# Kernel tuning notes

Measured on AMD Instinct MI355X. Metric: run time of the kernel, lower is better.

The kernel has to match this reference:

```python
"""One layer of a bidirectional hybrid encoder trunk applied to two request groups with shared weights.

Layer (post-norm, DeepNorm):
  proj = x @ w_in  -> [MLA q-latent | MLA kv-latent | MLA rotary key | Hyena (x1, x2, v) | branch gates]
  A = Hyena order-2 bidirectional gated long convolution (FFT), projected to D_MODEL
  B = multi-head latent attention (low-rank q/kv, decoupled rotary key), bidirectional, projected to D_MODEL
  x = LayerNorm(alpha*x + (sigmoid(g_A)*A + sigmoid(g_B)*B) @ w_out)
  x = LayerNorm(alpha*x + ConvGatedMLP(x))
Inputs : x_prompt (BATCH, SEQ, D_MODEL), x_sample (DEC_BATCH, DEC_SEQ, D_MODEL), weights with leading DEPTH axis.
Outputs: (y_prompt (BATCH, SEQ, D_MODEL), y_sample (DEC_BATCH, DEC_SEQ, D_MODEL)).
"""
import math
import jax, jax.numpy as jnp
from jax import lax

D_MODEL = 1024
BATCH = 4
SEQ = 4096
DEPTH = 1
DEC_BATCH = 2
DEC_SEQ = 16384

MLA_HEADS = 8
QK_NOPE = 128
QK_ROPE = 64
V_HEAD = 128
Q_LORA = 384
KV_LORA = 256
ROPE_BASE = 10000.0
Q_BLOCK = 128
HY_WIDTH = 1024
HY_ORDER = 2
HY_DIRS = 2
FILT_BANDS = 16
FILT_EMB = 1 + 2 * FILT_BANDS
FILT_HID = 64
FILT_OUT_SCALE = 0.005
DECAY_FAST = 0.3
DECAY_SLOW = 1.5
DECAY_TARGET = 1e-2
DECAY_SHIFT = 0.05
MAX_DECAY = math.log(DECAY_TARGET) / DECAY_FAST
MIN_DECAY = math.log(DECAY_TARGET) / DECAY_SLOW
D_FF = 2816
IN_Q = Q_LORA
IN_KV = KV_LORA
IN_KR = QK_ROPE
IN_HY = 3 * HY_WIDTH
IN_GATE = 2 * D_MODEL
IN_COLS = IN_Q + IN_KV + IN_KR + IN_HY + IN_GATE
IN_SPLITS = (IN_Q, IN_Q + IN_KV, IN_Q + IN_KV + IN_KR, IN_Q + IN_KV + IN_KR + IN_HY)
DN_ALPHA = (2.0 * DEPTH) ** 0.25
DN_BETA = (8.0 * DEPTH) ** -0.25
LN_EPS = 1e-5
RMS_EPS = 1e-6


def layer_norm(x, g, b):
    xf = x.astype(jnp.float32)
    mu = jnp.mean(xf, axis=-1, keepdims=True)
    xc = xf - mu
    var = jnp.mean(xc * xc, axis=-1, keepdims=True)
    return (xc * lax.rsqrt(var + LN_EPS) * g.astype(jnp.float32) + b.astype(jnp.float32)).astype(x.dtype)


def rms_norm(x, g):
    xf = x.astype(jnp.float32)
    ms = jnp.mean(xf * xf, axis=-1, keepdims=True)
    return (xf * lax.rsqrt(ms + RMS_EPS) * g.astype(jnp.float32)).astype(x.dtype)


def dwconv3(u, w, b):
    up = jnp.pad(u, ((0, 0), (1, 1), (0, 0)))
    return up[:, :-2] * w[0] + up[:, 1:-1] * w[1] + up[:, 2:] * w[2] + b


def rope_tables(L):
    pos = jnp.arange(L, dtype=jnp.float32)
    inv = ROPE_BASE ** (-jnp.arange(0, QK_ROPE, 2, dtype=jnp.float32) / QK_ROPE)
    ang = pos[:, None] * inv[None, :]
    return jnp.cos(ang), jnp.sin(ang)


def apply_rope(x, cos, sin):
    x1, x2 = jnp.split(x, 2, axis=-1)
    return jnp.concatenate([x1 * cos - x2 * sin, x1 * sin + x2 * cos], axis=-1)


def mla_branch(c_q, c_kv, k_r, q_norm_g, w_uq, kv_norm_g, w_ukv, w_o_mla):
    B, L, _ = c_q.shape
    q = (rms_norm(c_q, q_norm_g) @ w_uq).reshape(B, L, MLA_HEADS, QK_NOPE + QK_ROPE)
    kv = (rms_norm(c_kv, kv_norm_g) @ w_ukv).reshape(B, L, MLA_HEADS, QK_NOPE + V_HEAD)
    q_nope, q_rope = q[..., :QK_NOPE], q[..., QK_NOPE:]
    k_nope, v = kv[..., :QK_NOPE], kv[..., QK_NOPE:]
    cos, sin = rope_tables(L)
    q_rope = apply_rope(q_rope, cos[None, :, None, :], sin[None, :, None, :])
    k_rope = apply_rope(k_r, cos[None], sin[None])
    scale = (QK_NOPE + QK_ROPE) ** -0.5
    nblk = L // Q_BLOCK
    qn_b = q_nope.reshape(B, nblk, Q_BLOCK, MLA_HEADS, QK_NOPE).transpose(1, 0, 2, 3, 4)
    qr_b = q_rope.reshape(B, nblk, Q_BLOCK, MLA_HEADS, QK_ROPE).transpose(1, 0, 2, 3, 4)

    def attend(blk):
        qn, qr = blk
        s = (jnp.einsum('bqhd,bkhd->bhqk', qn, k_nope).astype(jnp.float32)
             + jnp.einsum('bqhr,bkr->bhqk', qr, k_rope).astype(jnp.float32)) * scale
        p = jax.nn.softmax(s, axis=-1).astype(v.dtype)
        return jnp.einsum('bhqk,bkhd->bqhd', p, v)

    o = lax.map(attend, (qn_b, qr_b))
    o = o.transpose(1, 0, 2, 3, 4).reshape(B, L, MLA_HEADS * V_HEAD)
    return o @ w_o_mla


def hyena_filters(L, filt_w1, filt_b1, filt_freq, filt_w2, filt_b2, filt_w3):
    f32 = jnp.float32
    pos = jnp.arange(L, dtype=f32)
    t = pos / max(L - 1, 1)
    bands = jnp.linspace(1e-4, FILT_BANDS - 1, FILT_BANDS, dtype=f32)
    ang = (2.0 * math.pi * pos / L)[:, None] * bands[None, :]
    z = jnp.concatenate([t[:, None], jnp.cos(ang), -jnp.sin(ang)], axis=-1)
    freq = filt_freq.astype(f32)
    h = jnp.sin(freq * (z @ filt_w1.astype(f32) + filt_b1.astype(f32)))
    h = jnp.sin(freq * (h @ filt_w2.astype(f32) + filt_b2.astype(f32)))
    h = h @ filt_w3.astype(f32)
    deltas = jnp.abs(jnp.linspace(MIN_DECAY, MAX_DECAY, HY_WIDTH, dtype=f32))
    window = jnp.exp(-t[:, None] * deltas[None, :]) + DECAY_SHIFT
    return h.reshape(L, HY_DIRS, HY_ORDER, HY_WIDTH) * window[:, None, None, :]


def long_conv(v, h_fwd, h_bwd, skip):
    L, C = h_fwd.shape
    k = jnp.concatenate([h_fwd, jnp.zeros((1, C), jnp.float32), h_bwd[:0:-1]], axis=0)
    vf = jnp.fft.rfft(v, n=2 * L, axis=1)
    kf = jnp.fft.rfft(k, axis=0)
    y = jnp.fft.irfft(vf * kf[None], n=2 * L, axis=1)[:, :L]
    return y + v * skip.astype(jnp.float32)


def hyena_branch(u, short_w, short_b, filt_w1, filt_b1, filt_freq, filt_w2, filt_b2, filt_w3, hy_skip, w_o_hy):
    L = u.shape[1]
    u = dwconv3(u, short_w, short_b)
    x1, x2, v = jnp.split(u, 3, axis=-1)
    h = hyena_filters(L, filt_w1, filt_b1, filt_freq, filt_w2, filt_b2, filt_w3)
    z = v.astype(jnp.float32)
    for n, gate in enumerate((x1, x2)):
        z = gate.astype(jnp.float32) * long_conv(z, h[:, 0, n], h[:, 1, n], hy_skip[n])
    return z.astype(u.dtype) @ w_o_hy


def encoder_layer(x, w_in, short_w, short_b, q_norm_g, w_uq, kv_norm_g, w_ukv, w_o_mla,
                  filt_w1, filt_b1, filt_freq, filt_w2, filt_b2, filt_w3, hy_skip, w_o_hy,
                  w_out, ln1_g, ln1_b, w_ffn_up, dw_w, dw_b, w_ffn_down, ln2_g, ln2_b):
    proj = x @ w_in
    c_q, c_kv, k_r, u_hy, g = jnp.split(proj, IN_SPLITS, axis=-1)
    o_mla = mla_branch(c_q, c_kv, k_r, q_norm_g, w_uq, kv_norm_g, w_ukv, w_o_mla)
    o_hy = hyena_branch(u_hy, short_w, short_b, filt_w1, filt_b1, filt_freq, filt_w2, filt_b2,
                        filt_w3, hy_skip, w_o_hy)
    g_hy, g_mla = jnp.split(g, 2, axis=-1)
    merged = jax.nn.sigmoid(g_hy) * o_hy + jax.nn.sigmoid(g_mla) * o_mla
    x = layer_norm(DN_ALPHA * x + merged @ w_out, ln1_g, ln1_b)
    a, b = jnp.split(x @ w_ffn_up, 2, axis=-1)
    hmid = jax.nn.gelu(dwconv3(a, dw_w, dw_b), approximate=False) * b
    return layer_norm(DN_ALPHA * x + hmid @ w_ffn_down, ln2_g, ln2_b)


def setup_inputs(seed: int = 0) -> dict:
    key = jax.random.key(seed)
    ks = jax.random.split(key, 32)

    def nrm(k, shape, scale):
        return jax.random.normal(k, shape, jnp.float32) * scale

    def gain(k, shape):
        return 1.0 + nrm(k, shape, 0.02)

    Dp = DEPTH
    return {
        "x_prompt": nrm(ks[0], (BATCH, SEQ, D_MODEL), 1.0),
        "x_sample": nrm(ks[1], (DEC_BATCH, DEC_SEQ, D_MODEL), 1.0),
        "w_in": nrm(ks[2], (Dp, D_MODEL, IN_COLS), D_MODEL ** -0.5),
        "short_w": nrm(ks[3], (Dp, 3, IN_HY), 3 ** -0.5),
        "short_b": nrm(ks[4], (Dp, IN_HY), 0.02),
        "q_norm_g": gain(ks[5], (Dp, Q_LORA)),
        "w_uq": nrm(ks[6], (Dp, Q_LORA, MLA_HEADS * (QK_NOPE + QK_ROPE)), Q_LORA ** -0.5),
        "kv_norm_g": gain(ks[7], (Dp, KV_LORA)),
        "w_ukv": nrm(ks[8], (Dp, KV_LORA, MLA_HEADS * (QK_NOPE + V_HEAD)), KV_LORA ** -0.5),
        "w_o_mla": nrm(ks[9], (Dp, MLA_HEADS * V_HEAD, D_MODEL), (MLA_HEADS * V_HEAD) ** -0.5),
        "filt_w1": nrm(ks[10], (Dp, FILT_EMB, FILT_HID), FILT_EMB ** -0.5),
        "filt_b1": nrm(ks[11], (Dp, FILT_HID), 0.1),
        "filt_freq": gain(ks[12], (Dp, FILT_HID)),
        "filt_w2": nrm(ks[13], (Dp, FILT_HID, FILT_HID), FILT_HID ** -0.5),
        "filt_b2": nrm(ks[14], (Dp, FILT_HID), 0.1),
        "filt_w3": nrm(ks[15], (Dp, FILT_HID, HY_DIRS * HY_ORDER * HY_WIDTH), FILT_OUT_SCALE),
        "hy_skip": nrm(ks[16], (Dp, HY_ORDER, HY_WIDTH), 0.5),
        "w_o_hy": nrm(ks[17], (Dp, HY_WIDTH, D_MODEL), HY_WIDTH ** -0.5),
        "w_out": nrm(ks[18], (Dp, D_MODEL, D_MODEL), D_MODEL ** -0.5 * DN_BETA),
        "ln1_g": gain(ks[19], (Dp, D_MODEL)),
        "ln1_b": nrm(ks[20], (Dp, D_MODEL), 0.02),
        "w_ffn_up": nrm(ks[21], (Dp, D_MODEL, 2 * D_FF), D_MODEL ** -0.5),
        "dw_w": nrm(ks[22], (Dp, 3, D_FF), 3 ** -0.5),
        "dw_b": nrm(ks[23], (Dp, D_FF), 0.02),
        "w_ffn_down": nrm(ks[24], (Dp, D_FF, D_MODEL), D_FF ** -0.5 * DN_BETA),
        "ln2_g": gain(ks[25], (Dp, D_MODEL)),
        "ln2_b": nrm(ks[26], (Dp, D_MODEL), 0.02),
    }


def reference(x_prompt, x_sample, w_in, short_w, short_b, q_norm_g, w_uq, kv_norm_g, w_ukv, w_o_mla,
              filt_w1, filt_b1, filt_freq, filt_w2, filt_b2, filt_w3, hy_skip, w_o_hy,
              w_out, ln1_g, ln1_b, w_ffn_up, dw_w, dw_b, w_ffn_down, ln2_g, ln2_b):
    y_prompt = x_prompt
    y_sample = x_sample
    for i in range(DEPTH):
        lp = (w_in[i], short_w[i], short_b[i], q_norm_g[i], w_uq[i], kv_norm_g[i], w_ukv[i], w_o_mla[i],
              filt_w1[i], filt_b1[i], filt_freq[i], filt_w2[i], filt_b2[i], filt_w3[i], hy_skip[i], w_o_hy[i],
              w_out[i], ln1_g[i], ln1_b[i], w_ffn_up[i], dw_w[i], dw_b[i], w_ffn_down[i], ln2_g[i], ln2_b[i])
        y_prompt = encoder_layer(y_prompt, *lp)
        y_sample = encoder_layer(y_sample, *lp)
    return (y_prompt, y_sample)
```

## Files before the change

kernel.hip:

```cpp
#include <hip/hip_runtime.h>
#include <hip/hip_cooperative_groups.h>
#include <cstdio>
#include <cstdint>
namespace cg = cooperative_groups;
namespace pg8 {
#define PG8_LAS __attribute__((address_space(3)))
typedef unsigned short bf16_t;
typedef short bf16x8 __attribute__((ext_vector_type(8)));
typedef float f32x4 __attribute__((ext_vector_type(4)));
typedef unsigned u32x4 __attribute__((ext_vector_type(4)));
constexpr int BM = 256, BK = 64, HALF = 128, HTB = HALF * BK * 2  , STAGE_BYTES = 8 * HTB, NXCD = 8, WGM = 8;

__host__ __device__ __forceinline__ int lds_byte(int r, int c) { const int st = (r >> 4) * 2 + (c >> 5), rr = r & 15, cc = c & 31, ob = rr * 64 + cc * 2; return st * 1024 + (ob ^ (((ob >> 9) & 1) << 5)); }
__host__ __device__ __forceinline__ void stage_rc(int b, int& R, int& C) { const int st = b / 1024, sb = b % 1024, swz = sb ^ (((sb >> 9) & 1) << 5); R = (st >> 1) * 16 + swz / 64; C = (st & 1) * 32 + (swz % 64) / 2; }
__host__ __device__ __forceinline__ int perm32(int rho) { const int n = rho >> 4, i = rho & 15; return 8 * (i >> 2) + 4 * n + (i & 3); }

struct Unit { int pm, pn; };
struct Gemm { const bf16_t* A; const bf16_t* Bt; int M, N, K; };

struct StaticOrder {
    int nM, nN, nwg, G, c;
    __host__ __device__ void init(int M, int N, int G_, int c_) { nM = M / BM; nN = N / BM; nwg = nM * nN; G = G_; c = c_; }
    __host__ __device__ bool next(int i, Unit& u) const {
        const long L = (long)i * G + c; if (L >= nwg) return false;
// ... 27 lines not shown
        voffA[i] = (unsigned)(R * K + C) * 2u; voffB[i] = (unsigned)(Rb * K + C) * 2u; }
    const size_t kstep = (size_t)(BK * 2);
    const size_t hstep = (size_t)HALF * K * 2;
    const size_t tstep = 2 * hstep;
    const unsigned ldsw = (unsigned)wid * 1024u;
    const int aoff = lds_byte(wr * 64 + fr, fq * 8), boff = lds_byte(wc * 32 + fr, fq * 8);
#define PG8_SA(b, h) (((b) * 2 + (h)) * HTB)
#define PG8_SB(b, h) ((4 + (b) * 2 + (h)) * HTB)
#define PG8_STAGE(bufoff, gbase, voff) do { _Pragma("unroll") for (int _i = 0; _i < 2; ++_i) \
        __builtin_amdgcn_global_load_lds((const unsigned*)((const char*)(gbase) + (voff)[_i]), (PG8_LAS unsigned*)(lds + (bufoff) + ldsw + _i * 8192), 16, 0, 0); } while (0)
#define PG8_LDA(dst, b, h) do { _Pragma("unroll") for (int m = 0; m < 4; ++m) _Pragma("unroll") for (int k = 0; k < 2; ++k) dst[m][k] = *(const PG8_LAS bf16x8*)(lds + PG8_SA(b, h) + aoff + m * 2048 + k * 1024); } while (0)
#define PG8_LDB(dst, b, h) do { _Pragma("unroll") for (int n = 0; n < 2; ++n) _Pragma("unroll") for (int k = 0; k < 2; ++k) dst[n][k] = *(const PG8_LAS bf16x8*)(lds + PG8_SB(b, h) + boff + n * 2048 + k * 1024); } while (0)
#define PG8_MMA(ai, bj, At, Bt) do { __builtin_amdgcn_s_setprio(1); _Pragma("unroll") for (int m = 0; m < 4; ++m) _Pragma("unroll") for (int n = 0; n < 2; ++n) _Pragma("unroll") for (int k = 0; k < 2; ++k) \
        acc[ai][bj][m][n] = __builtin_amdgcn_mfma_f32_16x16x32_bf16(Bt[n][k], At[m][k], acc[ai][bj][m][n], 0, 0, 0); __builtin_amdgcn_s_setprio(0); } while (0)
#define PG8_WAIT_V(n) asm volatile("s_waitcnt vmcnt(" #n ")" ::: "memory")
#define PG8_WAIT_L(n) asm volatile("s_waitcnt lgkmcnt(" #n ")" ::: "memory")
#define PG8_BAR __builtin_amdgcn_s_barrier()
#define PG8_SCHED __builtin_amdgcn_sched_barrier(0)
    Unit cur, nxt; int ui = 0;
    if (!S.next(0, cur)) return;
    f32x4 acc[2][2][4][2];
#pragma unroll
    for (int a = 0; a < 2; ++a)
#pragma unroll
        for (int b = 0; b < 2; ++b)
#pragma unroll
            for (int m = 0; m < 4; ++m)
#pragma unroll
                for (int n = 0; n < 2; ++n) acc[a][b][m][n] = (f32x4){0.f, 0.f, 0.f, 0.f};
    bf16x8 At[4][2], B0[2][2], B1[2][2];
    const char* cA = (const char*)g.A + (size_t)cur.pm * tstep; const char* cB = (const char*)g.Bt + (size_t)cur.pn * tstep;
    S.a_ready(cur);
    if constexpr (SP2) {
        PG8_STAGE(PG8_SB(0, 0), cB, voffB); PG8_STAGE(PG8_SB(0, 1), cB + hstep, voffB); PG8_STAGE(PG8_SA(0, 0), cA, voffA); PG8_STAGE(PG8_SA(0, 1), cA + hstep, voffA);
        if (wr == 1) PG8_BAR;
        PG8_WAIT_V(2); PG8_BAR;
        PG8_STAGE(PG8_SB(1, 0), cB + kstep, voffB); PG8_STAGE(PG8_SA(1, 0), cA + kstep, voffA); PG8_STAGE(PG8_SB(1, 1), cB + hstep + kstep, voffB);
        PG8_WAIT_V(6); PG8_BAR;
    } else {
        PG8_STAGE(PG8_SB(0, 0), cB, voffB); PG8_STAGE(PG8_SA(0, 0), cA, voffA); PG8_STAGE(PG8_SB(0, 1), cB + hstep, voffB); PG8_STAGE(PG8_SA(0, 1), cA + hstep, voffA);
        if (wr == 1) PG8_BAR;
        PG8_WAIT_V(4); PG8_BAR;
        PG8_STAGE(PG8_SB(1, 0), cB + kstep, voffB); PG8_STAGE(PG8_SA(1, 0), cA + kstep, voffA); PG8_STAGE(PG8_SB(1, 1), cB + hstep + kstep, voffB);
        PG8_WAIT_V(6); PG8_BAR;
    }
    for (;;) {
        const bool has_next = S.next(ui + 1, nxt);
        const char* nA = has_next ? (const char*)g.A + (size_t)nxt.pm * tstep : cA; const char* nB = has_next ? (const char*)g.Bt + (size_t)nxt.pn * tstep : cB;
        for (int t = 0; t < nt; t += 2) {
            const bool last = (t == nt - 2);
            const char* a1 = cA + (size_t)(t + 1) * kstep;
            const char* a2 = last ? nA : cA + (size_t)(t + 2) * kstep; const char* b2 = last ? nB : cB + (size_t)(t + 2) * kstep;
            const char* a3 = a2 + kstep; const char* b3 = b2 + kstep;
            if (last && has_next) S.a_ready(nxt);
            if constexpr (SP2) {
            PG8_LDB(B0, 0, 0); PG8_LDB(B1, 0, 1); PG8_SCHED; PG8_LDA(At, 0, 0); PG8_STAGE(PG8_SA(1, 1), a1 + hstep, voffA);
            PG8_WAIT_V(8); PG8_WAIT_L(0); PG8_BAR; PG8_MMA(0, 0, At, B0); PG8_MMA(0, 1, At, B1); PG8_BAR; PG8_SCHED;
            PG8_LDA(At, 0, 1); PG8_STAGE(PG8_SB(0, 0), b2, voffB); PG8_STAGE(PG8_SB(0, 1), b2 + hstep, voffB); PG8_STAGE(PG8_SA(0, 0), a2, voffA);
            PG8_WAIT_V(8); PG8_WAIT_L(0); PG8_BAR; PG8_MMA(1, 0, At, B0); PG8_MMA(1, 1, At, B1); PG8_BAR; PG8_SCHED;
            PG8_LDB(B0, 1, 0); PG8_LDB(B1, 1, 1); PG8_SCHED; PG8_LDA(At, 1, 0); PG8_STAGE(PG8_SA(0, 1), a2 + hstep, voffA);
            PG8_WAIT_V(8); PG8_WAIT_L(0); PG8_BAR; PG8_MMA(0, 0, At, B0); PG8_MMA(0, 1, At, B1); PG8_BAR; PG8_SCHED;
            PG8_LDA(At, 1, 1); PG8_STAGE(PG8_SB(1, 0), b3, voffB); PG8_STAGE(PG8_SB(1, 1), b3 + hstep, voffB); PG8_STAGE(PG8_SA(1, 0), a3, voffA);
            PG8_WAIT_V(8); PG8_WAIT_L(0); PG8_BAR; PG8_MMA(1, 0, At, B0); PG8_MMA(1, 1, At, B1); PG8_BAR; PG8_SCHED;
            } else {
            PG8_LDB(B0, 0, 0); PG8_SCHED; PG8_LDA(At, 0, 0); PG8_STAGE(PG8_SA(1, 1), a1 + hstep, voffA);
            PG8_WAIT_L(8); PG8_BAR; PG8_WAIT_L(0); PG8_MMA(0, 0, At, B0); PG8_BAR; PG8_SCHED;
            PG8_LDB(B1, 0, 1); PG8_STAGE(PG8_SB(0, 0), b2, voffB);
            PG8_BAR; PG8_WAIT_L(0); PG8_MMA(0, 1, At, B1); PG8_BAR;
            PG8_LDA(At, 0, 1); PG8_STAGE(PG8_SA(0, 0), a2, voffA);
            PG8_BAR; PG8_WAIT_L(0); PG8_MMA(1, 0, At, B0); PG8_BAR; PG8_SCHED;
            PG8_STAGE(PG8_SB(0, 1), b2 + hstep, voffB);
            PG8_WAIT_V(6); PG8_BAR; PG8_MMA(1, 1, At, B1); PG8_BAR;
            PG8_LDB(B0, 1, 0); PG8_SCHED; PG8_LDA(At, 1, 0); PG8_STAGE(PG8_SA(0, 1), a2 + hstep, voffA);
            PG8_WAIT_L(8); PG8_BAR; PG8_WAIT_L(0); PG8_MMA(0, 0, At, B0); PG8_BAR; PG8_SCHED;
            PG8_LDB(B1, 1, 1); PG8_STAGE(PG8_SB(1, 0), b3, voffB);
            PG8_BAR; PG8_WAIT_L(0); PG8_MMA(0, 1, At, B1); PG8_BAR;
            PG8_LDA(At, 1, 1); PG8_STAGE(PG8_SA(1, 0), a3, voffA);
            PG8_BAR; PG8_WAIT_L(0); PG8_MMA(1, 0, At, B0); PG8_BAR; PG8_SCHED;
            PG8_STAGE(PG8_SB(1, 1), b3 + hstep, voffB);
            PG8_WAIT_V(6); PG8_BAR; PG8_MMA(1, 1, At, B1); PG8_BAR;
            }
        }
        if constexpr (ALIGN_EPI) { if (wr == 0) PG8_BAR; }
        if constexpr (!Epi::AFTER_DRAIN) { E(acc, cur, wr, wc, fr, fq); S.done(cur); }
        if (!has_next) break;
#pragma unroll
        for (int a = 0; a < 2; ++a)
#pragma unroll
            for (int b = 0; b < 2; ++b)
#pragma unroll
                for (int m = 0; m < 4; ++m)
#pragma unroll
                    for (int n = 0; n < 2; ++n) acc[a][b][m][n] = (f32x4){0.f, 0.f, 0.f, 0.f};
        cur = nxt; cA = nA; cB = nB; ++ui;
        if constexpr (ALIGN_EPI) { if (wr == 1) PG8_BAR; }
    }
    PG8_WAIT_V(0);
    if constexpr (!ALIGN_EPI) { if (wr == 0) PG8_BAR; }
    PG8_BAR;
    if constexpr (Epi::AFTER_DRAIN) { E.fused(acc, cur, wr, wc, fr, fq, lds, wid, lane); S.done(cur); }
#undef PG8_SA
#undef PG8_SB
#undef PG8_STAGE
#undef PG8_LDA
#undef PG8_LDB
#undef PG8_MMA
#undef PG8_WAIT_V
#undef PG8_WAIT_L
#undef PG8_BAR
#undef PG8_SCHED
}
}

#ifndef EN_PRO
#define EN_PRO 1
#endif
#ifndef EN_HY14
#define EN_HY14 1
#endif
#ifndef EN_HY12
#define EN_HY12 1
#endif
#ifndef EN_ATT
#define EN_ATT 1
#endif
#ifndef EN_GEMM
#define EN_GEMM 0xffff
#endif
#ifndef EPI_FENCE
#define EPI_FENCE 1
#endif
#ifndef G_ALIGN
#define G_ALIGN true
#endif
#ifndef G_SP2
#define G_SP2 true
#endif
#ifndef REP_ATT
#define REP_ATT 1
#endif
#ifndef REP_HY
#define REP_HY 1
#endif
#ifndef REP_G
#define REP_G 1
#endif
#ifndef REP_SM
#define REP_SM 1
#endif
#ifndef MK_MULTI
#define MK_MULTI 0
#endif
#define LAS __attribute__((address_space(3)))
using pg8::bf16_t; using pg8::f32x4; using pg8::u32x4; using pg8::Unit;
typedef float c2 __attribute__((ext_vector_type(2)));

constexpr int TC = 16384;
constexpr int LDS_BYTES = 139264;
constexpr float DN_ALPHA = 1.189207115002721f, LN_EPS = 1e-5f, RMS_EPS = 1e-6f;
constexpr size_t MiB = 1u << 20;
constexpr size_t WS_WIN = 0, WS_WUQ = 12 * MiB, WS_WUKV = 14 * MiB, WS_WOMLA = 15 * MiB, WS_WOHY = 17 * MiB, WS_WOUT = 19 * MiB, WS_WUP = 21 * MiB,
                 WS_WDOWN = 32 * MiB, WS_W3B = 38 * MiB, WS_COS = 40 * MiB, WS_SIN = 42 * MiB, WS_H2B = 44 * MiB, WS_SSQ = 50 * MiB, WS_Z = 52 * MiB,
                 WS_UT = 116 * MiB, WS_FT = 308 * MiB, WS_ZT = 436 * MiB,
                 WS_CQ = 116 * MiB, WS_CKV = 128 * MiB, WS_KR = 136 * MiB, WS_G = 138 * MiB, WS_Q = 202 * MiB, WS_KV = 250 * MiB, WS_O = 314 * MiB,
                 WS_MG = 346 * MiB, WS_X1B = 378 * MiB, WS_HM = 410 * MiB, WS_AB = 116 * MiB, WS_END = 512 * MiB;

__device__ __forceinline__ float bflo(unsigned w) { return __uint_as_float(w << 16); }
__device__ __forceinline__ float bfhi(unsigned w) { return __uint_as_float(w & 0xffff0000u); }
__device__ __forceinline__ float bf2f(bf16_t v) { return __uint_as_float(((unsigned)v) << 16); }
__device__ __forceinline__ unsigned pk(float lo, float hi) { return pg8::cvt_pk_bf16(lo, hi); }
__device__ __forceinline__ bf16_t f2bf(float v) { return (bf16_t)(pk(v, 0.f) & 0xffffu); }
__device__ __forceinline__ void st8(bf16_t* p, f32x4 a, f32x4 b) { u32x4 w; w.x = pk(a[0], a[1]); w.y = pk(a[2], a[3]); w.z = pk(b[0], b[1]); w.w = pk(b[2], b[3]); *(u32x4*)p = w; }
__device__ __forceinline__ void ld8(const bf16_t* p, f32x4& a, f32x4& b) { const u32x4 w = *(const u32x4*)p;
    a[0] = bflo(w.x); a[1] = bfhi(w.x); a[2] = bflo(w.y); a[3] = bfhi(w.y); b[0] = bflo(w.z); b[1] = bfhi(w.z); b[2] = bflo(w.w); b[3] = bfhi(w.w); }

template <class F> struct Epi8 {
    static constexpr bool PERM = true, AFTER_DRAIN = false;
    F f;
    __device__ __forceinline__ void operator()(const f32x4 (&acc)[2][2][4][2], const Unit& u, int wr, int wc, int fr, int fq) const {
        const int row0 = u.pm * pg8::BM + wr * 64 + fr, col0 = u.pn * pg8::BM + wc * 32 + 8 * fq;
#pragma unroll
        for (int ai = 0; ai < 2; ++ai)
#pragma unroll
            for (int m = 0; m < 4; ++m)
#pragma unroll
                for (int bj = 0; bj < 2; ++bj) { f(row0 + ai * pg8::HALF + m * 16, col0 + bj * pg8::HALF, acc[ai][bj][m][0], acc[ai][bj][m][1], fq);
                  if (EPI_FENCE) asm volatile("" ::: "memory"); }
    }
};
__device__ __forceinline__ void rope8(f32x4& a, f32x4& b, const float* cosT, const float* sinT, int pos, int i0) {
    const f32x4 c = *(const f32x4*)(cosT + pos * 32 + i0), s = *(const f32x4*)(sinT + pos * 32 + i0);
    f32x4 oa, ob;
    oa[0] = a[0] * c[0] - a[1] * s[0]; oa[1] = a[0] * s[0] + a[1] * c[0]; oa[2] = a[2] * c[1] - a[3] * s[1]; oa[3] = a[2] * s[1] + a[3] * c[1];
    ob[0] = b[0] * c[2] - b[1] * s[2]; ob[1] = b[0] * s[2] + b[1] * c[2]; ob[2] = b[2] * c[3] - b[3] * s[3]; ob[3] = b[2] * s[3] + b[3] * c[3];
    a = oa; b = ob;
}
__device__ __forceinline__ float sigm(float x) { return 1.0f / (1.0f + __expf(-x)); }
struct FTm { bf16_t *CQ, *CKV, *KR, *G; float* ssq; const float *cosT, *sinT; int seqmask;
    __device__ __forceinline__ void operator()(int row, int col, f32x4 a, f32x4 b, int fq) const {
        if (col < 640) {
            float s = (a[0] * a[0] + a[1] * a[1]) + (a[2] * a[2] + a[3] * a[3]) + (b[0] * b[0] + b[1] * b[1]) + (b[2] * b[2] + b[3] * b[3]);
            s += __shfl_xor(s, 16); s += __shfl_xor(s, 32);
            if (col < 384) { st8(CQ + (size_t)row * 384 + col, a, b); if (fq == 0) __hip_atomic_fetch_add(ssq + row * 2, s, __ATOMIC_RELAXED, __HIP_MEMORY_SCOPE_AGENT); }
            else { st8(CKV + (size_t)row * 256 + (col - 384), a, b); if (fq == 0) __hip_atomic_fetch_add(ssq + row * 2 + 1, s, __ATOMIC_RELAXED, __HIP_MEMORY_SCOPE_AGENT); }
        } else if (col < 704) {
            const int j = col - 640; rope8(a, b, cosT, sinT, row & seqmask, j >> 1); st8(KR + (size_t)row * 64 + j, a, b);
        } else if (col < 2752) {
#pragma unroll
            for (int i = 0; i < 4; ++i) { a[i] = sigm(a[i]); b[i] = sigm(b[i]); }
            st8(G + (size_t)row * 2048 + (col - 704), a, b);
        }
    }
};
struct FQ { bf16_t* Q; const float* ssq; const float *cosT, *sinT; int seqmask;
    __device__ __forceinline__ void operator()(int row, int col, f32x4 a, f32x4 b, int) const {
        const float rs = rsqrtf(ssq[row * 2] * (1.0f / 384.0f) + RMS_EPS); a = a * rs; b = b * rs;
        if (col >= 1024) rope8(a, b, cosT, sinT, row & seqmask, ((col - 1024) & 63) >> 1);
        st8(Q + (size_t)row * 1536 + col, a, b);
    }
};
struct FKV { bf16_t* KV; const float* ssq;
    __device__ __forceinline__ void operator()(int row, int col, f32x4 a, f32x4 b, int) const {
        const float rs = rsqrtf(ssq[row * 2 + 1] * (1.0f / 256.0f) + RMS_EPS); st8(KV + (size_t)row * 2048 + col, a * rs, b * rs);
    }
};
struct FBf { bf16_t* O; size_t ld;
    __device__ __forceinline__ void operator()(int row, int col, f32x4 a, f32x4 b, int) const { st8(O + (size_t)row * ld + col, a, b); }
};
struct FFilt { bf16_t* FT; int L;
    __device__ __forceinline__ void operator()(int row, int col, f32x4 a, f32x4 b, int) const {
        const int c = row & 1023; const float MIN_DECAY = -3.0701134573253944f, MAX_DECAY = -15.350567286626973f;
        const float kk = -1.4426950408889634f * fabsf(MIN_DECAY + (MAX_DECAY - MIN_DECAY) * ((float)c * (1.0f / 1023.0f))) / (float)(L - 1); const float fc = (float)col;
#pragma unroll
        for (int i = 0; i < 4; ++i) { a[i] *= __builtin_amdgcn_exp2f((fc + (float)i) * kk) + 0.05f; b[i] *= __builtin_amdgcn_exp2f((fc + (float)(4 + i)) * kk) + 0.05f; }
        st8(FT + (size_t)row * L + col, a, b);
    }
};
struct FM1 { bf16_t* MG; const bf16_t* G;
    __device__ __forceinline__ void operator()(int row, int col, f32x4 a, f32x4 b, int) const {
        f32x4 ga, gb; ld8(G + (size_t)row * 2048 + col, ga, gb); st8(MG + (size_t)row * 1024 + col, a * ga, b * gb);
    }
};
struct FM2 { bf16_t* MG; const bf16_t* G;
    __device__ __forceinline__ void operator()(int row, int col, f32x4 a, f32x4 b, int) const {
        f32x4 ga, gb, pa, pb; ld8(G + (size_t)row * 2048 + 1024 + col, ga, gb); ld8(MG + (size_t)row * 1024 + col, pa, pb);
        st8(MG + (size_t)row * 1024 + col, pa + a * ga, pb + b * gb);
    }
};
struct FOut { float* Y; const float* X;
    __device__ __forceinline__ void operator()(int row, int col, f32x4 a, f32x4 b, int) const {
        const size_t o = (size_t)row * 1024 + col; const f32x4 xa = *(const f32x4*)(X + o), xb = *(const f32x4*)(X + o + 4);
        *(f32x4*)(Y + o) = xa * DN_ALPHA + a; *(f32x4*)(Y + o + 4) = xb * DN_ALPHA + b;
    }
};
struct FDown { float* Y;
    __device__ __forceinline__ void operator()(int row, int col, f32x4 a, f32x4 b, int) const {
        const size_t o = (size_t)row * 1024 + col; const f32x4 xa = *(const f32x4*)(Y + o), xb = *(const f32x4*)(Y + o + 4);
        *(f32x4*)(Y + o) = xa * DN_ALPHA + a; *(f32x4*)(Y + o + 4) = xb * DN_ALPHA + b;
    }
};
template <int ID, class F> __device__ __forceinline__ void run_gemm(PG8_LAS unsigned char* lds, const bf16_t* A, const bf16_t* Bt, int M, int N, int K, const F& f) {
  if constexpr ((EN_GEMM >> ID) & 1) {
    asm volatile("" : "+s"(M), "+s"(N), "+s"(K));
    pg8::Gemm g{A, Bt, M, N, K}; pg8::StaticOrder S; S.init(M, N, (int)gridDim.x, (int)blockIdx.x);
    Epi8<F> E{f};
    pg8::gemm_phase<Epi8<F>, pg8::StaticOrder, G_ALIGN, (ID != 0 && ID != 3)>(lds, g, S, E);
  }
}

namespace att {
typedef short bf16x8 __attribute__((ext_vector_type(8)));
typedef short s16x4 __attribute__((ext_vector_type(4)));
typedef float f32x16 __attribute__((ext_vector_type(16)));
constexpr int NW = 8, QBLK = 32, KVBLK = 64, LDQ = 1536, LDK = 2048, LDKR = 64, LDO = 1024;
constexpr float SCALE = 0.07216878364870323f, THR = 8.f;
constexpr int SHM_V = 16384, SHM_K = 24576;
#define AKSWZ(row, colB) ((row) * 384 + ((colB) ^ (((row) & 7) << 4)))
#define SBAR() __builtin_amdgcn_sched_barrier(0)
__device__ __forceinline__ int crow(int r, int hi) { return (r & 3) + 8 * (r >> 2) + 4 * hi; }
__device__ __forceinline__ void partialSM(f32x16& p0, f32x16& p1, float& m_reg, float& mn, float& alpha) {
  constexpr float C = SCALE * 1.4426950408889634f;
  float pmax = p0[0]; for (int r = 1; r < 16; ++r) pmax = fmaxf(pmax, p0[r]); for (int r = 0; r < 16; ++r) pmax = fmaxf(pmax, p1[r]);
  { auto rr = __builtin_amdgcn_permlane32_swap(__float_as_uint(pmax), __float_as_uint(pmax), false, false);
    pmax = fmaxf(__uint_as_float(rr[0]), __uint_as_float(rr[1])); }
  if (__builtin_expect(__all(pmax - m_reg <= THR / SCALE), 1)) { mn = m_reg; alpha = 1.f; }
  else { mn = fmaxf(m_reg, pmax); alpha = __builtin_amdgcn_exp2f((m_reg - mn) * C); m_reg = mn; }
  float mnC = -mn * C;
  for (int r = 0; r < 16; ++r) p0[r] = fmaf(p0[r], C, mnC); for (int r = 0; r < 16; ++r) p1[r] = fmaf(p1[r], C, mnC);
  for (int r = 0; r < 16; ++r) p0[r] = __builtin_amdgcn_exp2f(p0[r]);
}
__device__ __forceinline__ void finishSM(f32x16& p0, f32x16& p1, float alpha, float& l_reg, bf16x8& pa0, bf16x8& pa1, bf16x8& pa2, bf16x8& pa3) {
  for (int r = 0; r < 16; ++r) p1[r] = __builtin_amdgcn_exp2f(p1[r]);
  float ps = 0; for (int r = 0; r < 16; ++r) ps += p0[r]; for (int r = 0; r < 16; ++r) ps += p1[r];
  { auto rr = __builtin_amdgcn_permlane32_swap(__float_as_uint(ps), __float_as_uint(ps), false, false);
    ps = __uint_as_float(rr[0]) + __uint_as_float(rr[1]); }
  l_reg = l_reg * alpha + ps;
#define PK4(P, BASE, OUT) do { unsigned a0 = pk(P[BASE + 0], P[BASE + 1]), a1 = pk(P[BASE + 2], P[BASE + 3]);   \
    unsigned b0 = pk(P[BASE + 4], P[BASE + 5]), b1 = pk(P[BASE + 6], P[BASE + 7]);                              \
    auto r0 = __builtin_amdgcn_permlane32_swap(a0, b0, false, false); auto r1 = __builtin_amdgcn_permlane32_swap(a1, b1, false, false); \
    u32x4 w = {r0[0], r1[0], r0[1], r1[1]}; OUT = *reinterpret_cast<bf16x8*>(&w); } while (0)
  PK4(p0, 0, pa0); PK4(p0, 8, pa1); PK4(p1, 0, pa2); PK4(p1, 8, pa3);
#undef PK4
}
__device__ __forceinline__ void qkt(f32x16& p0, f32x16& p1, const char* Ks, const bf16x8* qr, const bf16x8* qrl, int r32, int hi) {
  p0 = f32x16{}; p1 = f32x16{};
  int kb[4];
#pragma unroll
  for (int dl = 0; dl < 4; ++dl) kb[dl] = r32 * 384 + ((dl * 32 + hi * 16) ^ ((r32 & 7) << 4));
#pragma unroll
  for (int d0 = 0; d0 < 12; ++d0) {
    bf16x8 b0 = *reinterpret_cast<const bf16x8*>(Ks + kb[d0 & 3] + (d0 >> 2) * 128);
    bf16x8 b1 = *reinterpret_cast<const bf16x8*>(Ks + kb[d0 & 3] + (d0 >> 2) * 128 + 32 * 384);
    const bf16x8 qv = (d0 < 8) ? qr[d0 & 7] : qrl[(d0 - 8) * 64];
    p0 = __builtin_amdgcn_mfma_f32_32x32x16_bf16(b0, qv, p0, 0, 0, 0);
    p1 = __builtin_amdgcn_mfma_f32_32x32x16_bf16(b1, qv, p1, 0, 0, 0); }
// ... 218 lines not shown
        __syncthreads();
#pragma unroll 1
        for (int q = 0; q < NSEQ; ++q)
#pragma unroll (UNR)
            for (int i = 0; i < NP2; ++i) { const int j = tid + 512 * i; const int oA = (2 * q) * L, oB = (2 * q + 1) * L; c2 zA, zB; HY_LOADZ(zA, zB);
                LAS c2* p = X + q * SS + 2 * j + (j >> 3); p[0] = cmul((c2){zA.x, zB.x}, twid((float)(2 * j) * inv2L)); p[1] = cmul((c2){zA.y, zB.y}, twid((float)(2 * j + 1) * inv2L)); }
        __syncthreads(); fft_fwd<LOGN>(X, NSEQ, tid);
#pragma unroll 1
        for (int q = 0; q < NSEQ; ++q)
#pragma unroll (UNR)
            for (int i = 0; i < NP2; ++i) { const int j = tid + 512 * i; LAS c2* p = X + q * SS + 2 * j + (j >> 3); const f4 k = *(const f4*)(KS + 2 * j);
                p[0] = cmul(p[0], (c2){k[0], k[1]}); p[1] = cmul(p[1], (c2){k[2], k[3]}); }
        __syncthreads(); fft_inv<LOGN>(X, NSEQ, tid);
#pragma unroll 1
        for (int q = 0; q < NSEQ; ++q)
#pragma unroll 2
            for (int i = 0; i < NP2; ++i) { const int j = tid + 512 * i; const int oA = (2 * q) * L, oB = (2 * q + 1) * L; c2 zA, zB; HY_LOADZ(zA, zB);
                LAS c2* p = X + q * SS + 2 * j + (j >> 3); const c2 yn0 = p[0], yn1 = p[1]; const f4 yc = *(const f4*)(YC + q * L + 2 * j);
                const c2 y0 = ((c2){yc[0], yc[1]} + cmulc(yn0, twid((float)(2 * j) * inv2L))) * invL2 + (c2){zA.x, zB.x} * skip;
                const c2 y1 = ((c2){yc[2], yc[3]} + cmulc(yn1, twid((float)(2 * j + 1) * inv2L))) * invL2 + (c2){zA.y, zB.y} * skip;
                const c2 gA = dw3p<L>(ug + oA, j, g0, g1, g2, gb), gB = dw3p<L>(ug + oB, j, g0, g1, g2, gb);
                *(unsigned*)(zt + oA + 2 * j) = pk(y0.x * gA.x, y1.x * gA.y); *(unsigned*)(zt + oB + 2 * j) = pk(y0.y * gB.x, y1.y * gB.y); }
        __syncthreads();
    }
#undef HY_LOADZ
#undef HY_LOADK
}
}

__device__ __forceinline__ int colmap(int mode, int n) {
    if (mode == 0) return n;
    if (mode == 1) {
        if (n >= 2816) return 704 + (n - 2816);
        if (n < 640) return n;
        if (n < 704) { const int j = n - 640; return 640 + (j >> 1) + 32 * (j & 1); }
        if (n < 2752) return 3776 + (n - 704);
        return -1;
    }
    if (n < 1024) return (n >> 7) * 192 + (n & 127);
    { const int h = (n - 1024) >> 6, j = (n - 1024) & 63; return h * 192 + 128 + (j >> 1) + 32 * (j & 1); }
}
__device__ __forceinline__ void wtrans(float* tile  , const float* src, int ld, int K, int dstN, bf16_t* dst, int mode, const float* scale, int tid) {
    const int tk = K / 64, ntiles = (dstN / 64) * tk;
    for (int t = blockIdx.x; t < ntiles; t += gridDim.x) {
        const int n0 = (t / tk) * 64, k0 = (t % tk) * 64;
        { const int nn = tid & 63, col = colmap(mode, n0 + nn);
#pragma unroll
          for (int i = 0; i < 8; ++i) { const int kk = (tid >> 6) + 8 * i; float v = 0.f; if (col >= 0) { v = src[(size_t)(k0 + kk) * ld + col]; if (scale) v *= scale[k0 + kk]; } tile[kk * 65 + nn] = v; } }
        __syncthreads();
        { const int kk = tid & 63;
#pragma unroll
          for (int i = 0; i < 8; ++i) { const int nn = (tid >> 6) + 8 * i; dst[(size_t)(n0 + nn) * K + k0 + kk] = f2bf(tile[kk * 65 + nn]); } }
        __syncthreads();
    }
}
__device__ __forceinline__ void cvt_rows(const float* src, bf16_t* dst, size_t n8, int gtid, int gthreads) {
    for (size_t i = gtid; i < n8; i += gthreads) { const f32x4 a = *(const f32x4*)(src + i * 8), b = *(const f32x4*)(src + i * 8 + 4); st8(dst + i * 8, a, b); }
}
__device__ __forceinline__ float wsum(float v) { v += __shfl_xor(v, 1); v += __shfl_xor(v, 2); v += __shfl_xor(v, 4); v += __shfl_xor(v, 8); v += __shfl_xor(v, 16); v += __shfl_xor(v, 32); return v; }
__device__ __forceinline__ void ln_rows(float* Y, const float* g, const float* b, bf16_t* Xb, int nrows, int tid) {
    const int wid = tid >> 6, lane = tid & 63;
    f32x4 gv[4], bv[4];
#pragma unroll
    for (int k = 0; k < 4; ++k) { gv[k] = *(const f32x4*)(g + k * 256 + lane * 4); bv[k] = *(const f32x4*)(b + k * 256 + lane * 4); }
    for (int row = blockIdx.x * 8 + wid; row < nrows; row += gridDim.x * 8) {
        float* y = Y + (size_t)row * 1024; f32x4 v[4]; float s = 0.f;
#pragma unroll
        for (int k = 0; k < 4; ++k) { v[k] = *(const f32x4*)(y + k * 256 + lane * 4); s += (v[k][0] + v[k][1]) + (v[k][2] + v[k][3]); }
        const float mean = wsum(s) * (1.0f / 1024.0f); float q = 0.f;
#pragma unroll
        for (int k = 0; k < 4; ++k) { v[k] = v[k] - mean; q += (v[k][0] * v[k][0] + v[k][1] * v[k][1]) + (v[k][2] * v[k][2] + v[k][3] * v[k][3]); }
        const float rstd = rsqrtf(wsum(q) * (1.0f / 1024.0f) + LN_EPS);
#pragma unroll
        for (int k = 0; k < 4; ++k) { const f32x4 o = v[k] * rstd * gv[k] + bv[k]; *(f32x4*)(y + k * 256 + lane * 4) = o;
            if (Xb) { unsigned w0 = pk(o[0], o[1]), w1 = pk(o[2], o[3]); *(uint2*)(Xb + (size_t)row * 1024 + k * 256 + lane * 4) = make_uint2(w0, w1); } }
    }
}
__device__ __forceinline__ void ffn_mid(const bf16_t* AB, bf16_t* HM, const float* dw_w, const float* dw_b, int seqmask, int gtid, int gthreads) {
    typedef float f32x2 __attribute__((ext_vector_type(2)));
    for (int idx = gtid; idx < TC * 352; idx += gthreads) {
        const int row = idx / 352, col = (idx % 352) * 8, pos = row & seqmask;
        const bf16_t* p = AB + (size_t)row * 5632 + col;
        f32x4 a0a = {0.f, 0.f, 0.f, 0.f}, a0b = a0a, a2a = a0a, a2b = a0a, a1a, a1b, ga, gb;
        ld8(p, a1a, a1b); ld8(p + 2816, ga, gb);
        if (pos > 0) ld8(p - 5632, a0a, a0b);
        if (pos < seqmask) ld8(p + 5632, a2a, a2b);
        const f32x4 w0a = *(const f32x4*)(dw_w + col), w0b = *(const f32x4*)(dw_w + col + 4), w1a = *(const f32x4*)(dw_w + 2816 + col), w1b = *(const f32x4*)(dw_w + 2816 + col + 4),
                    w2a = *(const f32x4*)(dw_w + 5632 + col), w2b = *(const f32x4*)(dw_w + 5632 + col + 4), ba = *(const f32x4*)(dw_b + col), bb = *(const f32x4*)(dw_b + col + 4);
        f32x4 ta = a0a * w0a + a1a * w1a + a2a * w2a + ba, tb = a0b * w0b + a1b * w1b + a2b * w2b + bb;
        const f32x2 r0 = pg8::gelu_pk((f32x2){ta[0], ta[1]}), r1 = pg8::gelu_pk((f32x2){ta[2], ta[3]}), r2 = pg8::gelu_pk((f32x2){tb[0], tb[1]}), r3 = pg8::gelu_pk((f32x2){tb[2], tb[3]});
        ta = (f32x4){r0.x, r0.y, r1.x, r1.y} * ga; tb = (f32x4){r2.x, r2.y, r3.x, r3.y} * gb;
        st8(HM + (size_t)row * 2816 + col, ta, tb);
    }
}
__device__ __forceinline__ void transpose_z(LAS bf16_t* tile  , const bf16_t* ZT, bf16_t* Z, int Tg, int tid) {
    const int tt = Tg / 64, ntiles = 16 * tt;
    for (int t = blockIdx.x; t < ntiles; t += gridDim.x) {
        const int c0 = (t / tt) * 64, t0 = (t % tt) * 64;
        { const int cc = tid >> 3, t8 = (tid & 7) * 8; const u32x4 w = *(const u32x4*)(ZT + (size_t)(c0 + cc) * Tg + t0 + t8);
          tile[(t8 + 0) * 72 + cc] = (bf16_t)(w.x & 0xffff); tile[(t8 + 1) * 72 + cc] = (bf16_t)(w.x >> 16); tile[(t8 + 2) * 72 + cc] = (bf16_t)(w.y & 0xffff); tile[(t8 + 3) * 72 + cc] = (bf16_t)(w.y >> 16);
          tile[(t8 + 4) * 72 + cc] = (bf16_t)(w.z & 0xffff); tile[(t8 + 5) * 72 + cc] = (bf16_t)(w.z >> 16); tile[(t8 + 6) * 72 + cc] = (bf16_t)(w.w & 0xffff); tile[(t8 + 7) * 72 + cc] = (bf16_t)(w.w >> 16); }
        __syncthreads();
        { const int r = tid >> 3, c8 = (tid & 7) * 8; const u32x4 w = *(const LAS u32x4*)(tile + r * 72 + c8); *(u32x4*)(Z + (size_t)(t0 + r) * 1024 + c0 + c8) = w; }
        __syncthreads();
    }
}

struct Params { const float* in[27]; float* out; unsigned char* ws; int lo, hi; };

__device__ __forceinline__ void prologue(const Params& P, unsigned char* smem, int tid) {
    unsigned char* ws = P.ws; float* tile = (float*)smem;
    const int gtid = blockIdx.x * 512 + tid, gthreads = gridDim.x * 512;
    wtrans(tile, P.in[2], 5824, 1024, 5888, (bf16_t*)(ws + WS_WIN), 1, nullptr, tid);
    wtrans(tile, P.in[6], 1536, 384, 1536, (bf16_t*)(ws + WS_WUQ), 2, P.in[5], tid);
    wtrans(tile, P.in[8], 2048, 256, 2048, (bf16_t*)(ws + WS_WUKV), 0, P.in[7], tid);
    wtrans(tile, P.in[9], 1024, 1024, 1024, (bf16_t*)(ws + WS_WOMLA), 0, nullptr, tid);
    wtrans(tile, P.in[17], 1024, 1024, 1024, (bf16_t*)(ws + WS_WOHY), 0, nullptr, tid);
    wtrans(tile, P.in[18], 1024, 1024, 1024, (bf16_t*)(ws + WS_WOUT), 0, nullptr, tid);
    wtrans(tile, P.in[21], 5632, 1024, 5632, (bf16_t*)(ws + WS_WUP), 0, nullptr, tid);
    wtrans(tile, P.in[24], 1024, 2816, 1024, (bf16_t*)(ws + WS_WDOWN), 0, nullptr, tid);
    { bf16_t* W3B = (bf16_t*)(ws + WS_W3B); const float* w3 = P.in[15];
      for (int i = gtid; i < 4096 * 128; i += gthreads) { const int k = i >> 12, o = i & 4095; W3B[o * 128 + k] = f2bf(w3[(k & 63) * 4096 + o]); } }
    cvt_rows(P.in[0], (bf16_t*)(P.out + (size_t)1 * TC * 1024), (size_t)TC * 1024 / 8, gtid, gthreads);
    cvt_rows(P.in[1], (bf16_t*)(P.out + (size_t)2 * TC * 1024), (size_t)2 * TC * 1024 / 8, gtid, gthreads);
    { float* cosT = (float*)(ws + WS_COS); float* sinT = (float*)(ws + WS_SIN);
      for (int i = gtid; i < 16384 * 32; i += gthreads) { const int pos = i >> 5, k = i & 31; const float inv = powf(10000.0f, -(float)(2 * k) / 64.0f); const float ang = (float)pos * inv;
          cosT[i] = cosf(ang); sinT[i] = sinf(ang); } }
    { float* ssq = (float*)(ws + WS_SSQ); for (int i = gtid; i < 3 * TC * 2; i += gthreads) ssq[i] = 0.f; }
    { bf16_t* H2B = (bf16_t*)(ws + WS_H2B); const float *w1 = P.in[10], *b1 = P.in[11], *fq = P.in[12], *w2 = P.in[13], *b2 = P.in[14];
      const int wid = tid >> 6, lane = tid & 63; const float fr = fq[lane];
      for (int row = blockIdx.x * 8 + wid; row < 20480; row += gridDim.x * 8) {
          const int L = row < 4096 ? 4096 : 16384, m = row < 4096 ? row : row - 4096;
          const float t = (float)m / (float)(L - 1); const int kb = lane & 15;
          const float band = 1e-4f + (float)kb * ((15.0f - 1e-4f) / 15.0f); const float a0 = (6.283185307179586f * (float)m) / (float)L; const float ang = a0 * band;
          const float cv = cosf(ang), sv = -sinf(ang);
          float acc = b1[lane] + t * w1[lane];
#pragma unroll
          for (int k = 0; k < 16; ++k) { acc += __shfl(cv, k) * w1[(1 + k) * 64 + lane]; acc += __shfl(sv, k) * w1[(17 + k) * 64 + lane]; }
          const float h1 = sinf(fr * acc);
          float acc2 = b2[lane];
#pragma unroll 8
          for (int k = 0; k < 64; ++k) acc2 += __shfl(h1, k) * w2[k * 64 + lane];
          const float h2 = sinf(fr * acc2);
          const bf16_t hi = f2bf(h2); H2B[(size_t)row * 128 + lane] = hi; H2B[(size_t)row * 128 + 64 + lane] = f2bf(h2 - bf2f(hi));
      } }
}

__global__ void __launch_bounds__(512, 2) mega(Params P) {
    extern __shared__ __attribute__((aligned(16))) unsigned char smem[];
    cg::grid_group grid = cg::this_grid();
    PG8_LAS unsigned char* lds = (PG8_LAS unsigned char*)smem;
    unsigned char* ws = P.ws; const int lo = P.lo, hi = P.hi;
    const int gthreads = gridDim.x * 512;
    int ph = 0;
#define PH_BEGIN if (ph >= lo && ph < hi) { int tid = threadIdx.x; asm volatile("" : "+v"(tid)); const int gtid = blockIdx.x * 512 + tid;
#define PH_END } ++ph; if (ph > lo && ph < hi) grid.sync();
    const float* cosT = (const float*)(ws + WS_COS); const float* sinT = (const float*)(ws + WS_SIN);
    bf16_t* WIN = (bf16_t*)(ws + WS_WIN);
    PH_BEGIN
#if EN_PRO
 prologue(P, smem, tid);
#endif
 PH_END
    for (int g = 0; g < 2; ++g) {
        const int L = g ? 16384 : 4096, Tg = g ? 2 * TC : TC, seqmask = L - 1;
        const bf16_t* xb = (const bf16_t*)(P.out + (size_t)(g ? 2 : 1) * TC * 1024);
        const bf16_t* H2 = (const bf16_t*)(ws + WS_H2B) + (g ? (size_t)4096 * 128 : 0);
        bf16_t* UT = (bf16_t*)(ws + WS_UT); bf16_t* FT = (bf16_t*)(ws + WS_FT); bf16_t* ZT = (bf16_t*)(ws + WS_ZT); bf16_t* Z = (bf16_t*)(ws + WS_Z);
        PH_BEGIN
            for (int rep = 0; rep < REP_G; ++rep) run_gemm<0>(lds, (const bf16_t*)(ws + WS_W3B), H2, 4096, L, 128, FFilt{FT, L});
            for (int rep = 0; rep < REP_G; ++rep) run_gemm<1>(lds, WIN + (size_t)2816 * 1024, xb, 3072, Tg, 1024, FBf{UT, (size_t)Tg});
        PH_END
        PH_BEGIN
            for (int rep = 0; rep < REP_HY; ++rep)
            for (int c = blockIdx.x; c < 1024; c += gridDim.x) {
                c2* KS = (c2*)(P.out + (size_t)(g ? 1 : 0) * TC * 1024) + (size_t)blockIdx.x * 32768; c2* YC = KS + 16384;
#if EN_HY14
                if (g) hy::hyena_item<14>((LAS c2*)smem, UT, Tg, FT, ZT, c, P.in[3], P.in[4], P.in[16], KS, YC, tid);
#endif
#if EN_HY12
                if (!g) hy::hyena_item<12>((LAS c2*)smem, UT, Tg, FT, ZT, c, P.in[3], P.in[4], P.in[16], KS, YC, tid);
#endif
            }
        PH_END
        for (int ck = 0; ck < (g ? 2 : 1); ++ck) {
            const int chunk = g ? 1 + ck : 0;
            const bf16_t* xbc = xb + (size_t)ck * TC * 1024;
            const float* xin = g ? P.in[1] + (size_t)ck * TC * 1024 : P.in[0];
            float* Y = P.out + (size_t)chunk * TC * 1024;
            float* ssq = (float*)(ws + WS_SSQ) + (size_t)chunk * TC * 2;
            bf16_t *CQ = (bf16_t*)(ws + WS_CQ), *CKV = (bf16_t*)(ws + WS_CKV), *KR = (bf16_t*)(ws + WS_KR), *G = (bf16_t*)(ws + WS_G), *Q = (bf16_t*)(ws + WS_Q), *KV = (bf16_t*)(ws + WS_KV),
                   *O = (bf16_t*)(ws + WS_O), *MG = (bf16_t*)(ws + WS_MG), *X1B = (bf16_t*)(ws + WS_X1B), *HM = (bf16_t*)(ws + WS_HM), *AB = (bf16_t*)(ws + WS_AB);
            PH_BEGIN
                if (ck == 0) transpose_z((LAS bf16_t*)smem, ZT, Z, Tg, tid);
                run_gemm<2>(lds, xbc, WIN, TC, 2816, 1024, FTm{CQ, CKV, KR, G, ssq, cosT, sinT, seqmask});
            PH_END
            PH_BEGIN
                for (int rep = 0; rep < REP_G; ++rep) run_gemm<3>(lds, CQ, (const bf16_t*)(ws + WS_WUQ), TC, 1536, 384, FQ{Q, ssq, cosT, sinT, seqmask});
                for (int rep = 0; rep < REP_G; ++rep) run_gemm<4>(lds, CKV, (const bf16_t*)(ws + WS_WUKV), TC, 2048, 256, FKV{KV, ssq});
            PH_END
            PH_BEGIN
                const int nqb = L / 256;
                for (int rep = 0; rep < REP_ATT; ++rep)
                for (int i = blockIdx.x; i < 512; i += gridDim.x) {
                    const int h = i & 7, combo = i >> 3, b = combo / nqb, qb = combo % nqb;
                    const size_t r0 = (size_t)b * L;
#if EN_ATT
                    att::attn_unit(Q + (r0 + (size_t)qb * 256) * 1536, KV + r0 * 2048 + h * 256, KV + r0 * 2048 + h * 256 + 128, KR + r0 * 64,
                                   O + (r0 + (size_t)qb * 256) * 1024 + h * 128, L, (char*)smem, h);
#endif
                }
            PH_END
            PH_BEGIN
                run_gemm<5>(lds, Z + (size_t)ck * TC * 1024, (const bf16_t*)(ws + WS_WOHY), TC, 1024, 1024, FM1{MG, G});
                run_gemm<6>(lds, O, (const bf16_t*)(ws + WS_WOMLA), TC, 1024, 1024, FM2{MG, G});
            PH_END
            PH_BEGIN
                for (int rep = 0; rep < REP_G; ++rep) run_gemm<7>(lds, MG, (const bf16_t*)(ws + WS_WOUT), TC, 1024, 1024, FOut{Y, xin});
            PH_END
            PH_BEGIN ln_rows(Y, P.in[19], P.in[20], X1B, TC, tid); PH_END
            PH_BEGIN
                for (int rep = 0; rep < REP_G; ++rep) run_gemm<8>(lds, X1B, (const bf16_t*)(ws + WS_WUP), TC, 5632, 1024, FBf{AB, (size_t)5632});
            PH_END
            PH_BEGIN for (int rep = 0; rep < REP_SM; ++rep) ffn_mid(AB, HM, P.in[22], P.in[23], seqmask, gtid, gthreads); PH_END
            PH_BEGIN
                run_gemm<9>(lds, HM, (const bf16_t*)(ws + WS_WDOWN), TC, 1024, 2816, FDown{Y});
            PH_END
            PH_BEGIN ln_rows(Y, P.in[25], P.in[26], nullptr, TC, tid); PH_END
        }
    }
}
constexpr int N_PHASES = 1 + 2 * 2 + 3 * 10;

extern "C" void kernel_launch(void* const* d_in, const int* in_sizes, int n_in, void* d_out, int out_size, void* d_ws, size_t ws_size, hipStream_t stream) {
    static int grid = 0;
    if (grid == 0) {
        if (n_in != 27 || out_size != 3 * TC * 1024 || ws_size < WS_END) { fprintf(stderr, "kernel_launch: unexpected shapes: n_in %d out %d ws %zu\n", n_in, out_size, ws_size); grid = -1; return; }
        int dev = 0, cus = 0, per_cu = 0;
        hipGetDevice(&dev); hipDeviceGetAttribute(&cus, hipDeviceAttributeMultiprocessorCount, dev);
        if (hipFuncSetAttribute((const void*)mega, hipFuncAttributeMaxDynamicSharedMemorySize, LDS_BYTES) != hipSuccess) { fprintf(stderr, "kernel_launch: hipFuncSetAttribute failed\n"); grid = -1; return; }
        if (hipOccupancyMaxActiveBlocksPerMultiprocessor(&per_cu, (const void*)mega, 512, LDS_BYTES) != hipSuccess || per_cu < 1) { fprintf(stderr, "kernel_launch: occupancy query says %d\n", per_cu); per_cu = 1; }
        (void)hipGetLastError();
        grid = cus * per_cu;
    }
    if (grid < 0) return;
    Params p{};
    for (int i = 0; i < 27; ++i) p.in[i] = (const float*)d_in[i];
    p.out = (float*)d_out; p.ws = (unsigned char*)d_ws;
#if MK_MULTI
    for (int i = 0; i < N_PHASES; ++i) { p.lo = i; p.hi = i + 1; hipLaunchKernelGGL(mega, dim3(grid), dim3(512), LDS_BYTES, stream, p); }
#else
    p.lo = 0; p.hi = N_PHASES;
    void* args[] = {&p};
    hipError_t e = hipLaunchCooperativeKernel((void*)mega, dim3(grid), dim3(512), args, LDS_BYTES, stream);
    if (e != hipSuccess) fprintf(stderr, "cooperative launch failed: %s (grid %d)\n", hipGetErrorString(e), grid);
#endif
}
```

Before: 8.222 ms.

## Replace cooperative grid.sync with hierarchical per-XCD atomic barrier

Adds a two-level grid barrier. Each block counts in on a per-XCD counter, and the last arrival of each XCD increments a top-level counter and then releases its XCD through a generation word. It replaces grid.sync for every phase boundary after the first, aiming to cut cross-die atomic traffic and barrier latency across the roughly 35 phase syncs. It adds a memset of the barrier words before each launch and a spin timeout fallback, and its correctness depends on careful fence ordering.

```diff
diff --git a/kernel.hip b/kernel.hip
--- a/kernel.hip
+++ b/kernel.hip
@@ -203,15 +203,83 @@
 #define MK_MULTI 0
 #endif
 #define LAS __attribute__((address_space(3)))
+#define XB_TMO      128
+#define XB_XCNT(j)  (256  + 64 * (j))
+#define XB_XSUB(j)  (1280 + 64 * (j))
+#define XB_XGEN(j)  (2304 + 64 * (j))
+#define XB_TOP      3328
+#define XB_TOPGEN   3392
+#define XCD_BAR_WORDS 3456
+#define XB_SPIN_CAP (1u << 18)
+__device__ __forceinline__ unsigned xb_ld(unsigned* p)              { return __hip_atomic_load(p, __ATOMIC_RELAXED, __HIP_MEMORY_SCOPE_AGENT); }
+__device__ __forceinline__ unsigned xb_add(unsigned* p, unsigned v) { return __hip_atomic_fetch_add(p, v, __ATOMIC_RELAXED, __HIP_MEMORY_SCOPE_AGENT); }
+__device__ __forceinline__ unsigned xb_xcc_id() { return (unsigned)__builtin_amdgcn_s_getreg((3 << 11) | 20) & 0xFu; }
+#define XB_SPIN(cond, bar) do { unsigned _sp = 0; while (cond) { __builtin_amdgcn_s_sleep(1); \
+    if ((++_sp & 255u) == 0u) { if (xb_ld(&(bar)[XB_TMO])) break; if (_sp > XB_SPIN_CAP) { atomicAdd(&(bar)[XB_TMO], 1u); break; } } } } while (0)
+
+struct XcdBarrier {
+    unsigned* bar; unsigned x;
+    volatile LAS unsigned* st;
+};
+
+__device__ __forceinline__ XcdBarrier xcd_barrier_post(unsigned* bar, volatile LAS unsigned* st) {
+    XcdBarrier b; b.bar = bar; b.x = xb_xcc_id(); b.st = st;
+    if (threadIdx.x == 0) (void)xb_add(&bar[XB_XCNT(b.x)], 1u);
+    return b;
+}
+__device__ __forceinline__ void xcd_barrier_complete(unsigned* bar, unsigned x, unsigned& nloc, unsigned& nx) {
+    const unsigned G = gridDim.x * gridDim.y * gridDim.z;
+    unsigned sum, cnt, mine, sp = 0u;
+    for (;;) {
+        sum = 0u; cnt = 0u; mine = 0u;
+#pragma unroll
+        for (unsigned j = 0; j < 16; ++j) { const unsigned c = xb_ld(&bar[XB_XCNT(j)]); sum += c; cnt += (c > 0u) ? 1u : 0u; mine = (j == x) ? c : mine; }
+        if (sum == G) break;
+        __builtin_amdgcn_s_sleep(1);
+        if ((++sp & 255u) == 0u) { if (xb_ld(&bar[XB_TMO])) break; if (sp > XB_SPIN_CAP) { atomicAdd(&bar[XB_TMO], 1u); break; } }
+    }
+    nloc = mine > 0u ? mine : 1u; nx = cnt > 0u ? cnt : 1u;
+}
+
+__device__ __forceinline__ void xcd_barrier(const XcdBarrier& b) {
+    asm volatile("s_waitcnt vmcnt(0)" ::: "memory");
+    __syncthreads();
+    if (threadIdx.x == 0) {
+        unsigned* bar = b.bar;
+        __builtin_amdgcn_s_waitcnt(0);
+        unsigned nloc = b.st[0], nx = b.st[1];
+        if (nloc == 0u) { xcd_barrier_complete(bar, b.x, nloc, nx); b.st[0] = nloc; b.st[1] = nx; }
+        const unsigned old = xb_add(&bar[XB_XSUB(b.x)], 1u);
+        const unsigned gen = old / nloc;
+        if (old + 1u == (gen + 1u) * nloc) {
+            __builtin_amdgcn_fence(__ATOMIC_RELEASE, "agent");
+            asm volatile("s_waitcnt vmcnt(0)" ::: "memory");
+            const unsigned og = xb_add(&bar[XB_TOP], 1u);
+            const unsigned tg = og / nx;
+            if (og + 1u == (tg + 1u) * nx) xb_add(&bar[XB_TOPGEN], 1u);
+            else XB_SPIN(xb_ld(&bar[XB_TOPGEN]) == tg, bar);
+            __builtin_amdgcn_fence(__ATOMIC_ACQUIRE, "agent");
+            xb_add(&bar[XB_XGEN(b.x)], 1u);
+            asm volatile("s_waitcnt vmcnt(0)" ::: "memory");
+        } else {
+            XB_SPIN(xb_ld(&bar[XB_XGEN(b.x)]) == gen, bar);
+            __builtin_amdgcn_fence(__ATOMIC_ACQUIRE, "agent");
+            asm volatile("s_waitcnt vmcnt(0)" ::: "memory");
+        }
+    }
+    __syncthreads();
+}
+
 using pg8::bf16_t; using pg8::f32x4; using pg8::u32x4; using pg8::Unit;
 typedef float c2 __attribute__((ext_vector_type(2)));
 
 constexpr int TC = 16384;
-constexpr int LDS_BYTES = 139264;
+constexpr int LDS_FFT = 139264;
+constexpr int LDS_BYTES = LDS_FFT + 16;
 constexpr float DN_ALPHA = 1.189207115002721f, LN_EPS = 1e-5f, RMS_EPS = 1e-6f;
 constexpr size_t MiB = 1u << 20;
 constexpr size_t WS_WIN = 0, WS_WUQ = 12 * MiB, WS_WUKV = 14 * MiB, WS_WOMLA = 15 * MiB, WS_WOHY = 17 * MiB, WS_WOUT = 19 * MiB, WS_WUP = 21 * MiB,
-                 WS_WDOWN = 32 * MiB, WS_W3B = 38 * MiB, WS_COS = 40 * MiB, WS_SIN = 42 * MiB, WS_H2B = 44 * MiB, WS_SSQ = 50 * MiB, WS_Z = 52 * MiB,
+                 WS_WDOWN = 32 * MiB, WS_W3B = 38 * MiB, WS_COS = 40 * MiB, WS_SIN = 42 * MiB, WS_H2B = 44 * MiB, WS_SSQ = 50 * MiB, WS_BAR = 51 * MiB, WS_Z = 52 * MiB,
                  WS_UT = 116 * MiB, WS_FT = 308 * MiB, WS_ZT = 436 * MiB,
                  WS_CQ = 116 * MiB, WS_CKV = 128 * MiB, WS_KR = 136 * MiB, WS_G = 138 * MiB, WS_Q = 202 * MiB, WS_KV = 250 * MiB, WS_O = 314 * MiB,
                  WS_MG = 346 * MiB, WS_X1B = 378 * MiB, WS_HM = 410 * MiB, WS_AB = 116 * MiB, WS_END = 512 * MiB;
@@ -736,9 +804,13 @@
     PG8_LAS unsigned char* lds = (PG8_LAS unsigned char*)smem;
     unsigned char* ws = P.ws; const int lo = P.lo, hi = P.hi;
     const int gthreads = gridDim.x * 512;
+    volatile LAS unsigned* xst = (volatile LAS unsigned*)(lds + LDS_FFT);
+    if (threadIdx.x == 0) { xst[0] = 0u; xst[1] = 0u; }
+    __syncthreads();
+    XcdBarrier gbar = xcd_barrier_post((unsigned*)(ws + WS_BAR), xst);
     int ph = 0;
 #define PH_BEGIN if (ph >= lo && ph < hi) { int tid = threadIdx.x; asm volatile("" : "+v"(tid)); const int gtid = blockIdx.x * 512 + tid;
-#define PH_END } ++ph; if (ph > lo && ph < hi) grid.sync();
+#define PH_END } ++ph; if (ph > lo && ph < hi) { if (ph == 1) grid.sync(); else xcd_barrier(gbar); }
     const float* cosT = (const float*)(ws + WS_COS); const float* sinT = (const float*)(ws + WS_SIN);
     bf16_t* WIN = (bf16_t*)(ws + WS_WIN);
     PH_BEGIN
@@ -828,6 +900,7 @@
         grid = cus * per_cu;
     }
     if (grid < 0) return;
+    if (hipMemsetAsync((char*)d_ws + WS_BAR, 0, XCD_BAR_WORDS * 4, stream) != hipSuccess) { fprintf(stderr, "kernel_launch: memset of barrier words failed\n"); return; }
     Params p{};
     for (int i = 0; i < 27; ++i) p.in[i] = (const float*)d_in[i];
     p.out = (float*)d_out; p.ws = (unsigned char*)d_ws;
```

Measured after the change: 7.743 ms. 1.06x faster.
